# Optimization experiments

Measured on AMD Instinct MI355X. Metric: run time of the kernel, lower is better.

The kernel has to match this reference:

```python
import math
import jax, jax.numpy as jnp
from jax import lax

D_MODEL = 1024
BATCH = 8
SEQ = 2048
DEPTH = 2
DEC_BATCH = 128
DEC_SEQ = 1
PAST_LEN = 16384

H_RET = 4
DK_RET = 128
DV_RET = 256
H_GDN = 4
DK_GDN = 128
DV_GDN = 256
CONV_W = 4
H_X = 4
HD_X = 256
N_MEM = 256
D_FF = 2816
CHUNK = 64
ROPE_BASE = 10000.0
EPS = 1e-6

RET_QK = H_RET * DK_RET
RET_V = H_RET * DV_RET
GDN_QK = H_GDN * DK_GDN
GDN_V = H_GDN * DV_GDN
CONV_DIM = 2 * GDN_QK + GDN_V
X_W = H_X * HD_X
_W_IN_SIZES = (RET_QK, RET_QK, RET_V, RET_V, CONV_DIM, GDN_V, H_GDN, H_GDN, X_W, 3 * D_MODEL)
W_IN_DIM = sum(_W_IN_SIZES)
W_IN_SPLITS = tuple(sum(_W_IN_SIZES[:i]) for i in range(1, len(_W_IN_SIZES)))


def rms_norm(x, gain=None):
    xf = x.astype(jnp.float32)
    y = xf * lax.rsqrt(jnp.mean(xf * xf, axis=-1, keepdims=True) + EPS)
    if gain is not None:
        y = y * gain.astype(jnp.float32)
    return y.astype(x.dtype)


def l2_normalize(x):
    return x * lax.rsqrt(jnp.sum(x * x, axis=-1, keepdims=True) + EPS)


def swiglu(x, w_in, w_out):
    gate, up = jnp.split(x @ w_in, 2, axis=-1)
    return (jax.nn.silu(gate) * up) @ w_out


def rotary(x, pos):
    half = x.shape[-1] // 2
    inv_freq = ROPE_BASE ** (-jnp.arange(half, dtype=jnp.float32) / half)
    ang = pos.astype(jnp.float32)[:, None] * inv_freq[None, :]
    cos = jnp.cos(ang)[:, None, :]
    sin = jnp.sin(ang)[:, None, :]
    x1, x2 = x[..., :half], x[..., half:]
    return jnp.concatenate([x1 * cos - x2 * sin, x1 * sin + x2 * cos], axis=-1)


def heads_first(t):
    return jnp.swapaxes(t, 1, 2)


def chunk_decay_scan(q, k, v, g, beta, s0):
    b_, h_, L, dk = q.shape
    dv = v.shape[-1]
    c = min(CHUNK, L)
    n = -(-L // c)
    pad = n * c - L
    if pad:
        q, k, v = (jnp.pad(t, ((0, 0), (0, 0), (0, pad), (0, 0))) for t in (q, k, v))
        g = jnp.pad(g, ((0, 0), (0, 0), (0, pad)))
        if beta is not None:
            beta = jnp.pad(beta, ((0, 0), (0, 0), (0, pad)))
    q, k, v = (t.reshape(b_, h_, n, c, t.shape[-1]) for t in (q, k, v))
    b = jnp.cumsum(g.reshape(b_, h_, n, c), axis=-1)
    causal = jnp.tril(jnp.ones((c, c), dtype=bool))
    decay = jnp.exp(jnp.where(causal, b[..., :, None] - b[..., None, :], -jnp.inf))
    attn = jnp.einsum('bhncd,bhnmd->bhncm', q, k) * decay
    q_dec = q * jnp.exp(b)[..., None]
    k_dec = k * jnp.exp(b[..., -1:] - b)[..., None]
    chunk_decay = jnp.exp(b[..., -1])
    if beta is None:
        xs = (q_dec, k_dec, v, attn, chunk_decay)
    else:
        beta = beta.reshape(b_, h_, n, c)[..., None]
        k_beta = k * beta
        strict = jnp.tril(jnp.ones((c, c), dtype=bool), -1)
        a = jnp.where(strict, jnp.einsum('bhncd,bhnmd->bhncm', k_beta, k) * decay, 0.0)
        rhs = jnp.concatenate([v * beta, k_beta * jnp.exp(b)[..., None]], axis=-1)
        sol = lax.linalg.triangular_solve(a, rhs, left_side=True, lower=True, unit_diagonal=True)
        xs = (q_dec, k_dec, sol[..., :dv], attn, chunk_decay, sol[..., dv:])
    xs = tuple(jnp.moveaxis(t, 2, 0) for t in xs)

    def step(s, inp):
        q_c, k_c, u_c, a_c, d_c = inp[:5]
        v_new = u_c if beta is None else u_c - jnp.einsum('bhcd,bhde->bhce', inp[5], s)
        o_c = jnp.einsum('bhcd,bhde->bhce', q_c, s) + jnp.einsum('bhcm,bhme->bhce', a_c, v_new)
        s = s * d_c[..., None, None] + jnp.einsum('bhcd,bhce->bhde', k_c, v_new)
        return s, o_c

    s_fin, o = lax.scan(step, s0.astype(jnp.float32), xs)
    o = jnp.moveaxis(o, 0, 2).reshape(b_, h_, n * c, dv)[:, :, :L]
    return o, s_fin


def retention_branch(q_raw, k_raw, v_raw, g_raw, pos, s0):
    bsz, L, _ = q_raw.shape
    f32 = jnp.float32
    q = rotary(q_raw.astype(f32).reshape(bsz, L, H_RET, DK_RET), pos)
    k = rotary(k_raw.astype(f32).reshape(bsz, L, H_RET, DK_RET), pos) * DK_RET ** -0.5
    v = v_raw.astype(f32).reshape(bsz, L, H_RET, DV_RET)
    log_gamma = jnp.log1p(-jnp.exp2(-5.0 - jnp.arange(H_RET, dtype=f32)))
    g = jnp.broadcast_to(log_gamma[None, :, None], (bsz, H_RET, L))
    o, s = chunk_decay_scan(heads_first(q), heads_first(k), heads_first(v), g, None, s0)
    o = heads_first(rms_norm(o)).reshape(bsz, L, RET_V)
    return (jax.nn.silu(g_raw.astype(f32)) * o).astype(q_raw.dtype), s


def gated_delta_branch(qkv_raw, z_raw, a_raw, b_raw, conv_buf, conv_w, a_log, dt_bias, norm_w, s0):
    bsz, L, _ = qkv_raw.shape
    f32 = jnp.float32
    full = jnp.concatenate([conv_buf.astype(qkv_raw.dtype), qkv_raw], axis=1)
    conv = sum(full[:, j:j + L] * conv_w[j] for j in range(CONV_W))
    new_buf = full[:, L:]
    qkv = jax.nn.silu(conv.astype(f32))
    q, k, v = jnp.split(qkv, [GDN_QK, 2 * GDN_QK], axis=-1)
    q = l2_normalize(q.reshape(bsz, L, H_GDN, DK_GDN)) * DK_GDN ** -0.5
    k = l2_normalize(k.reshape(bsz, L, H_GDN, DK_GDN))
    v = v.reshape(bsz, L, H_GDN, DV_GDN)
    beta = jax.nn.sigmoid(b_raw.astype(f32))
    g = -jnp.exp(a_log.astype(f32)) * jax.nn.softplus(a_raw.astype(f32) + dt_bias.astype(f32))
    o, s = chunk_decay_scan(heads_first(q), heads_first(k), heads_first(v),
                            jnp.swapaxes(g, 1, 2), jnp.swapaxes(beta, 1, 2), s0)
    o = rms_norm(heads_first(o), norm_w)
    z = z_raw.astype(f32).reshape(bsz, L, H_GDN, DV_GDN)
    o = (o * jax.nn.silu(z)).reshape(bsz, L, GDN_V)
    return o.astype(qkv_raw.dtype), s, new_buf


def memory_attention(q_raw, mem_k, mem_v):
    bsz, L, _ = q_raw.shape
    q = q_raw.reshape(bsz, L, H_X, HD_X)
    s = jnp.einsum('blhd,bmhd->bhlm', q, mem_k.astype(q.dtype)).astype(jnp.float32) * HD_X ** -0.5
    prob = jax.nn.softmax(s, axis=-1).astype(q.dtype)
    o = jnp.einsum('bhlm,bmhd->blhd', prob, mem_v.astype(q.dtype))
    return o.reshape(bsz, L, X_W)


def token_mixing(xn, pos, mem_k, mem_v, s_ret, s_gdn, conv_buf, p):
    bsz, L, _ = xn.shape
    r_q, r_k, r_v, r_g, g_qkv, g_z, g_a, g_b, m_q, gates = jnp.split(xn @ p['w_in'], W_IN_SPLITS, axis=-1)
    o_ret, s_ret = retention_branch(r_q, r_k, r_v, r_g, pos, s_ret)
    o_gdn, s_gdn, conv_buf = gated_delta_branch(g_qkv, g_z, g_a, g_b, conv_buf, p['gdn_conv_w'],
                                                p['gdn_a_log'], p['gdn_dt_bias'], p['gdn_norm'], s_gdn)
    o_mem = memory_attention(m_q, mem_k, mem_v)
    gate = jax.nn.sigmoid(gates.astype(jnp.float32)).astype(xn.dtype).reshape(bsz, L, 3, D_MODEL)
    merged = (gate[:, :, 0] * (o_ret @ p['w_branch_ret'])
              + gate[:, :, 1] * (o_gdn @ p['w_branch_gdn'])
              + gate[:, :, 2] * (o_mem @ p['w_branch_mem']))
    return merged @ p['w_out'], s_ret, s_gdn, conv_buf


def decoder_layer(x, pos, mem_k, mem_v, s_ret, s_gdn, conv_buf, p):
    h = x + 0.5 * rms_norm(swiglu(rms_norm(x, p['n_ffn1_pre']), p['ffn1_w_in'], p['ffn1_w_out']), p['n_ffn1_post'])
    m, s_ret, s_gdn, conv_buf = token_mixing(rms_norm(h, p['n_mix_pre']), pos, mem_k, mem_v,
                                             s_ret, s_gdn, conv_buf, p)
    h = h + rms_norm(m, p['n_mix_post'])
    h = h + 0.5 * rms_norm(swiglu(rms_norm(h, p['n_ffn2_pre']), p['ffn2_w_in'], p['ffn2_w_out']), p['n_ffn2_post'])
    return h, s_ret, s_gdn, conv_buf


def setup_inputs(seed: int = 0) -> dict:
    key = jax.random.key(seed)
    keys = iter(jax.random.split(key, 40))

    def nrm(shape, scale):
        return scale * jax.random.normal(next(keys), shape, jnp.float32)

    def gain(width=D_MODEL):
        return 1.0 + nrm((DEPTH, width), 0.02)

    a_log = jnp.log(jax.random.uniform(next(keys), (DEPTH, H_GDN), jnp.float32, 1.0, 16.0))
    dt = jnp.exp(jax.random.uniform(next(keys), (DEPTH, H_GDN), jnp.float32, math.log(1e-3), math.log(1e-1)))
    dt_bias = dt + jnp.log(-jnp.expm1(-dt))
    return {
        'x_prompt': nrm((BATCH, SEQ, D_MODEL), 1.0),
        'x_sample': nrm((DEC_BATCH, DEC_SEQ, D_MODEL), 1.0),
        'mem_prompt': nrm((BATCH, N_MEM, D_MODEL), 1.0),
        'state_ret': nrm((DEPTH, DEC_BATCH, H_RET, DK_RET, DV_RET), 0.5),
        'state_gdn': nrm((DEPTH, DEC_BATCH, H_GDN, DK_GDN, DV_GDN), 0.5),
        'state_conv': nrm((DEPTH, DEC_BATCH, CONV_W - 1, CONV_DIM), 1.0),
        'cache_mem_k': nrm((DEPTH, DEC_BATCH, N_MEM, H_X, HD_X), 1.0),
        'cache_mem_v': nrm((DEPTH, DEC_BATCH, N_MEM, H_X, HD_X), 1.0),
        'norm_ffn1_pre': gain(),
        'norm_ffn1_post': gain(),
        'ffn1_w_in': nrm((DEPTH, D_MODEL, 2 * D_FF), D_MODEL ** -0.5),
        'ffn1_w_out': nrm((DEPTH, D_FF, D_MODEL), D_FF ** -0.5),
        'norm_mix_pre': gain(),
        'norm_mix_post': gain(),
        'w_in': nrm((DEPTH, D_MODEL, W_IN_DIM), D_MODEL ** -0.5),
        'gdn_conv_w': nrm((DEPTH, CONV_W, CONV_DIM), 0.5),
        'gdn_a_log': a_log,
        'gdn_dt_bias': dt_bias,
        'gdn_norm': gain(DV_GDN),
        'norm_mem': gain(),
        'w_mem_k': nrm((DEPTH, D_MODEL, X_W), D_MODEL ** -0.5),
        'w_mem_v': nrm((DEPTH, D_MODEL, X_W), D_MODEL ** -0.5),
        'w_branch_ret': nrm((DEPTH, RET_V, D_MODEL), RET_V ** -0.5),
        'w_branch_gdn': nrm((DEPTH, GDN_V, D_MODEL), GDN_V ** -0.5),
        'w_branch_mem': nrm((DEPTH, X_W, D_MODEL), X_W ** -0.5),
        'w_out': nrm((DEPTH, D_MODEL, D_MODEL), D_MODEL ** -0.5),
        'norm_ffn2_pre': gain(),
        'norm_ffn2_post': gain(),
        'ffn2_w_in': nrm((DEPTH, D_MODEL, 2 * D_FF), D_MODEL ** -0.5),
        'ffn2_w_out': nrm((DEPTH, D_FF, D_MODEL), D_FF ** -0.5),
    }


def reference(x_prompt, x_sample, mem_prompt, state_ret, state_gdn, state_conv, cache_mem_k, cache_mem_v,
              norm_ffn1_pre, norm_ffn1_post, ffn1_w_in, ffn1_w_out, norm_mix_pre, norm_mix_post, w_in,
              gdn_conv_w, gdn_a_log, gdn_dt_bias, gdn_norm, norm_mem, w_mem_k, w_mem_v,
              w_branch_ret, w_branch_gdn, w_branch_mem, w_out, norm_ffn2_pre, norm_ffn2_post,
              ffn2_w_in, ffn2_w_out):
    f32 = jnp.float32
    dt = x_prompt.dtype
    bp, sp = x_prompt.shape[0], x_prompt.shape[1]
    ss = x_sample.shape[1]
    pos_prompt = jnp.arange(sp)
    pos_sample = PAST_LEN + jnp.arange(ss)
    hp, hs = x_prompt, x_sample
    ret_p, gdn_p, conv_p, mk_p, mv_p, ret_s, gdn_s, conv_s = ([] for _ in range(8))
    for l in range(DEPTH):
        p = dict(n_ffn1_pre=norm_ffn1_pre[l], n_ffn1_post=norm_ffn1_post[l],
                 ffn1_w_in=ffn1_w_in[l], ffn1_w_out=ffn1_w_out[l],
                 n_mix_pre=norm_mix_pre[l], n_mix_post=norm_mix_post[l], w_in=w_in[l],
                 gdn_conv_w=gdn_conv_w[l], gdn_a_log=gdn_a_log[l], gdn_dt_bias=gdn_dt_bias[l],
                 gdn_norm=gdn_norm[l], w_branch_ret=w_branch_ret[l], w_branch_gdn=w_branch_gdn[l],
# ... rest of the reference not shown
```

## Files before the change

kernel.hip:

```cpp
#include <hip/hip_runtime.h>
#include <cstdio>
#include <cstdint>

#define LAS __attribute__((address_space(3)))
#define GAS __attribute__((address_space(1)))
typedef unsigned short bf16_t;
typedef short bf16x8 __attribute__((ext_vector_type(8)));
typedef short bf16x4 __attribute__((ext_vector_type(4)));
typedef float f32x4 __attribute__((ext_vector_type(4)));
typedef float f32x2 __attribute__((ext_vector_type(2)));
typedef unsigned u32x4 __attribute__((ext_vector_type(4)));
typedef unsigned u32x2 __attribute__((ext_vector_type(2)));
typedef __bf16 bf16x2_t __attribute__((ext_vector_type(2)));
typedef GAS unsigned gu32;

constexpr int D = 1024, SEQ = 2048, NB = 8, MP = NB * SEQ, MS = 128, MREAL = MP + MS, MPAD = 16640;
constexpr int DFF = 2816, NFFI = 2 * DFF, NWIN = 10240, WIN_RAW = 10248;
constexpr int NH = 4, DK = 128, DV = 256, CH = 64, NCH = SEQ / CH, NMEM = 256, CONVD = 2048;
constexpr int PC_RQ = 0, PC_RK = 512, PC_RV = 1024, PC_RG = 2048, PC_GQKV = 3072, PC_GZ = 5120, PC_MQ = 6144, PC_GATE = 7168;
constexpr float EPS = 1e-6f;
constexpr int PAST_LEN = 16384;

__device__ __forceinline__ unsigned f2bf(float f) { unsigned u = __builtin_bit_cast(unsigned, f); return (u + 0x7fffu + ((u >> 16) & 1u)) >> 16; }
__device__ __forceinline__ float bf2f(unsigned b) { return __builtin_bit_cast(float, b << 16); }
// ... 676 lines not shown
        const u32x2 lo = *(const LAS u32x2*)(wst + i * 136 + 32 * s + 4 * g), hi = *(const LAS u32x2*)(wst + i * 136 + 32 * s + 16 + 4 * g);
        *(u32x4*)(gch + GCH_W + ((i >> 4) * 4 + s) * 1024 + ((i & 15) + 16 * g) * 16) = (u32x4){lo.x, lo.y, hi.x, hi.y}; }
    __syncthreads();
}

__device__ __forceinline__ void mem_attn_unit(const Frame& F, int l, int u) {
    const int lane = F.lane, wv = F.wave, c = lane & 15, g = lane >> 4;
    const int bh = u >> 4, qb = u & 15, b = bh >> 2, h = bh & 3, mq = b * SEQ + qb * 128 + wv * 16;
    bf16x8 Qf[8]; { const unsigned qo = ((unsigned)(mq + c) * NWIN + PC_MQ + h * 256) * 2u;
#pragma unroll
        for (int s = 0; s < 8; ++s) Qf[s] = ldnat(F.PROJ(), qo, s, g); }
    asm volatile("s_waitcnt vmcnt(0)" ::: "memory");
    const unsigned char* kf = (const unsigned char*)F.MK() + ((((size_t)l * NB + b) * NH + h) << 17) + lane * 16;
    const unsigned char* vf = (const unsigned char*)F.MVT() + ((((size_t)l * NB + b) * NH + h) << 17) + lane * 16;
    LAS unsigned char* ring = F.lds;
#define ATT_DMA(ch_) do { const unsigned char* src_ = ((ch_) < 4 ? kf + (ch_) * 32768 : vf + ((ch_) - 4) * 32768); LAS unsigned char* dst_ = ring + ((ch_) % 3) * 32768; \
        _Pragma("unroll") for (int k_ = 0; k_ < 4; ++k_) __builtin_amdgcn_global_load_lds((const unsigned*)(src_ + (wv + 8 * k_) * 1024), (LAS unsigned*)(dst_ + (wv + 8 * k_) * 1024), 16, 0, 0); } while (0)
#define ATT_WAIT(n_) do { if ((n_) == 4) asm volatile("s_waitcnt vmcnt(4)" ::: "memory"); else if ((n_) == 8) asm volatile("s_waitcnt vmcnt(8)" ::: "memory"); else asm volatile("s_waitcnt vmcnt(12)" ::: "memory"); \
        __builtin_amdgcn_s_barrier(); asm volatile("" ::: "memory"); } while (0)
    ATT_DMA(0); ATT_DMA(1);
    f32x4 sacc[16]; bf16x8 Pf[8]; float inv = 1.f;
    bf16_t* obase = F.OBR() + 2 * OBR_STRIDE; const unsigned oo = ((unsigned)(mq + c) * D + h * 256 + 4 * g) * 2u;
#pragma unroll
    for (int ch = 0; ch < 8; ++ch) {
        ATT_WAIT((ch + 1 < 8 ? 4 : 0) + (ch - 1 >= 4 ? 4 : 0) + (ch - 2 >= 4 ? 4 : 0));
        if (ch + 2 < 8) ATT_DMA(ch + 2);
        const LAS unsigned char* Bq = ring + (ch % 3) * 32768 + lane * 16;
        if (ch < 4) {
#pragma unroll
            for (int k4 = 0; k4 < 4; ++k4) { f32x4 a0 = (f32x4){0.f, 0.f, 0.f, 0.f};
#pragma unroll
                for (int s = 0; s < 8; ++s) a0 = MFMA16(*(const LAS bf16x8*)(Bq + (k4 * 8 + s) * 1024), Qf[s], a0);
                sacc[4 * ch + k4] = a0; }
            if (ch == 3) {
                float mx = -3.0e38f;
#pragma unroll
                for (int kt = 0; kt < 16; ++kt)
#pragma unroll
                    for (int r = 0; r < 4; ++r) mx = fmaxf(mx, sacc[kt][r]);
                mx = fmaxf(mx, __shfl_xor(mx, 16)); mx = fmaxf(mx, __shfl_xor(mx, 32));
                float sum = 0.f; const float sc = 0.0625f * 1.4426950408889634f;
#pragma unroll
                for (int kt = 0; kt < 16; ++kt)
#pragma unroll
                    for (int r = 0; r < 4; ++r) { const float p = __builtin_amdgcn_exp2f((sacc[kt][r] - mx) * sc); sacc[kt][r] = p; sum += p; }
                sum += __shfl_xor(sum, 16); sum += __shfl_xor(sum, 32);
                inv = 1.f / sum;
#pragma unroll
                for (int ks = 0; ks < 8; ++ks) Pf[ks] = pack8(sacc[2 * ks], sacc[2 * ks + 1]);
            }
        } else {
#pragma unroll
            for (int e4 = 0; e4 < 4; ++e4) { f32x4 a0 = (f32x4){0.f, 0.f, 0.f, 0.f}; const int et = 4 * (ch - 4) + e4;
#pragma unroll
                for (int ks = 0; ks < 8; ++ks) a0 = MFMA16(*(const LAS bf16x8*)(Bq + (e4 * 8 + ks) * 1024), Pf[ks], a0);
                u32x2 w; w.x = pk2(a0[0] * inv, a0[1] * inv); w.y = pk2(a0[2] * inv, a0[3] * inv);
                *(u32x2*)((char*)obase + (oo + 32u * et)) = w; }
        }
        asm volatile("" ::: "memory");
    }
    asm volatile("s_waitcnt lgkmcnt(0)" ::: "memory"); __builtin_amdgcn_s_barrier(); asm volatile("" ::: "memory");
#undef ATT_DMA
#undef ATT_WAIT
}

template <bool GDN> __device__ __forceinline__ void scan_bh(const Frame& F, int l, int bh) {
    const int lane = F.lane, wv = F.wave, c = lane & 15, g = lane >> 4, b = bh >> 2, h = bh & 3, e0 = 32 * wv;
    constexpr int CHB = GDN ? GCH_BYTES : RCH_BYTES, NBLK = CHB / 1024, OQD = GDN ? GCH_QD : RCH_QD, OATT = GDN ? GCH_ATT : RCH_ATT, OKDT = GDN ? GCH_KDT : RCH_KDT, LBUF = 57344;
    const unsigned char* chb = (GDN ? F.GCH() : F.RCH()) + (size_t)(bh * 32) * CHB + lane * 16;
    LAS unsigned char* lbuf = F.lds;
    LAS float* ssq = (LAS float*)(F.lds + 2 * LBUF);
    const float lg = log1pf(-exp2f(-5.0f - (float)h)); const float dch_ret = fexp(lg * 64.f);
    f32x4 S[8][2];
#pragma unroll
    for (int t = 0; t < 8; ++t) { S[t][0] = (f32x4){0.f, 0.f, 0.f, 0.f}; S[t][1] = (f32x4){0.f, 0.f, 0.f, 0.f}; }
    const int colg = (GDN ? PC_GZ : PC_RG) + h * DV;
    bf16_t* obr = F.OBR() + (GDN ? OBR_STRIDE : 0); const bf16_t* PROJp = F.PROJ();
    f32x4 gn[2]; gn[0] = (f32x4){1.f, 1.f, 1.f, 1.f}; gn[1] = gn[0];
    if (GDN) { gn[0] = *(const f32x4*)(F.A->in[18] + l * DV + e0 + 4 * g); gn[1] = *(const f32x4*)(F.A->in[18] + l * DV + e0 + 16 + 4 * g); }
#define SCAN_STAGE(n_, bi_) do { _Pragma("unroll") for (int k_ = 0; k_ < (NBLK + 7) / 8; ++k_) { const int kb_ = wv + 8 * k_; if (kb_ < NBLK) \
        __builtin_amdgcn_global_load_lds((const unsigned*)(chb + (size_t)(n_) * CHB + kb_ * 1024), (LAS unsigned*)(lbuf + (bi_) * LBUF + kb_ * 1024), 16, 0, 0); } } while (0)
#define LFRAG(off_) (*(const LAS bf16x8*)(Bq + (off_)))
#define RAW_BAR() do { asm volatile("s_waitcnt lgkmcnt(0)" ::: "memory"); __builtin_amdgcn_s_barrier(); asm volatile("" ::: "memory"); } while (0)
#define LOAD_GATES(dst_, n_) do { unsigned m0o_ = (unsigned)(b * SEQ + (n_) * CH + c); asm volatile("" : "+v"(m0o_)); const unsigned pb_ = (m0o_ * NWIN + colg + e0 + 4 * g) * 2u; \
        _Pragma("unroll") for (int rt_ = 0; rt_ < 4; ++rt_) { dst_[rt_][0] = *(const u32x2*)((const char*)PROJp + (pb_ + (unsigned)(16 * rt_) * NWIN * 2u)); dst_[rt_][1] = *(const u32x2*)((const char*)PROJp + (pb_ + (unsigned)(16 * rt_) * NWIN * 2u + 32u)); } } while (0)
    u32x2 gw[4][2];
    SCAN_STAGE(0, 0);
    LOAD_GATES(gw, 0);
    asm volatile("s_waitcnt vmcnt(0)" ::: "memory"); RAW_BAR();
    for (int n = 0; n < NCH; ++n) {
        unsigned ci = (unsigned)(bh * 32 + n); asm volatile("" : "+v"(ci) :: "memory");
        const int m0 = b * SEQ + n * CH, buf = n & 1;
        const LAS unsigned char* Bq = lbuf + buf * LBUF + lane * 16;
        f32x4 vn[4][2]; bf16x8 Vb[2][2];
        if (GDN) {
            const float* up = F.GUT() + (size_t)(bh * 32 + n) * 16384 + (2 * wv) * 1024 + lane * 4;
#pragma unroll
            for (int rt = 0; rt < 4; ++rt) { vn[rt][0] = *(const f32x4*)(up + rt * 256); vn[rt][1] = *(const f32x4*)(up + 1024 + rt * 256); }
        } else {
            const unsigned char* vp = F.RVT() + (size_t)(bh * 32 + n) * 32768 + (2 * wv) * 2048 + lane * 16;
#pragma unroll
            for (int s = 0; s < 2; ++s) { Vb[s][0] = *(const bf16x8*)(vp + s * 1024); Vb[s][1] = *(const bf16x8*)(vp + 2048 + s * 1024); }
        }
        float dch = dch_ret;
        if (GDN) { unsigned dci = (unsigned)(bh * 32 + n) * 4u + (unsigned)(lane & 0) ; asm volatile("" : "+v"(dci)); dch = *(const float*)((const char*)F.GDCH() + dci); }
        CBAR();
        u32x2 gwn[4][2];
#define ISSUE_NEXT() do { if (n + 1 < NCH) { SCAN_STAGE(n + 1, buf ^ 1); CBAR(); LOAD_GATES(gwn, n + 1); } else { _Pragma("unroll") for (int rt_ = 0; rt_ < 4; ++rt_) { gwn[rt_][0] = gw[rt_][0]; gwn[rt_][1] = gw[rt_][1]; } } CBAR(); } while (0)
        bf16x8 Sb[4][2];
#pragma unroll
        for (int s = 0; s < 4; ++s) { Sb[s][0] = pack8(S[2 * s][0], S[2 * s + 1][0]); Sb[s][1] = pack8(S[2 * s][1], S[2 * s + 1][1]); }
        if (GDN) {
#pragma unroll
            for (int rt = 0; rt < 4; ++rt) { f32x4 p0 = (f32x4){0.f, 0.f, 0.f, 0.f}, p1 = p0;
#pragma unroll
                for (int s = 0; s < 4; ++s) { const bf16x8 A = LFRAG(GCH_W + (rt * 4 + s) * 1024); p0 = MFMA16(A, Sb[s][0], p0); p1 = MFMA16(A, Sb[s][1], p1); }
                vn[rt][0] -= p0; vn[rt][1] -= p1; if (rt & 1) CBAR(); }
#pragma unroll
            for (int s = 0; s < 2; ++s) { Vb[s][0] = pack8(vn[2 * s][0], vn[2 * s + 1][0]); Vb[s][1] = pack8(vn[2 * s][1], vn[2 * s + 1][1]); }
            CBAR();
            ISSUE_NEXT();
        }
        f32x4 OT[4][2];
#pragma unroll
        for (int rt = 0; rt < 4; ++rt) { f32x4 o0 = (f32x4){0.f, 0.f, 0.f, 0.f}, o1 = o0;
#pragma unroll
            for (int s = 0; s < 4; ++s) { const bf16x8 Bf = LFRAG(OQD + (rt * 4 + s) * 1024); o0 = MFMA16(Sb[s][0], Bf, o0); o1 = MFMA16(Sb[s][1], Bf, o1); }
            OT[rt][0] = o0; OT[rt][1] = o1; if (rt & 1) CBAR(); }
#pragma unroll
        for (int rt = 0; rt < 4; ++rt) { f32x4 o0 = OT[rt][0], o1 = OT[rt][1];
#pragma unroll
            for (int s = 0; s < 2; ++s) { const bf16x8 Bf = LFRAG(OATT + (rt * 2 + s) * 1024); o0 = MFMA16(Vb[s][0], Bf, o0); o1 = MFMA16(Vb[s][1], Bf, o1); }
            OT[rt][0] = o0; OT[rt][1] = o1; }
        CBAR();
        if (!GDN) ISSUE_NEXT();
#undef ISSUE_NEXT
#pragma unroll
        for (int t = 0; t < 8; ++t) { f32x4 s0 = S[t][0] * dch, s1 = S[t][1] * dch;
#pragma unroll
            for (int s = 0; s < 2; ++s) { const bf16x8 A = LFRAG(OKDT + (t * 2 + s) * 1024); s0 = MFMA16(A, Vb[s][0], s0); s1 = MFMA16(A, Vb[s][1], s1); }
            S[t][0] = s0; S[t][1] = s1; if ((t & 3) == 3) CBAR(); }
#pragma unroll
        for (int rt = 0; rt < 4; ++rt) { float q = 0.f;
#pragma unroll
            for (int r = 0; r < 4; ++r) q += OT[rt][0][r] * OT[rt][0][r] + OT[rt][1][r] * OT[rt][1][r];
            q += __shfl_xor(q, 16); q += __shfl_xor(q, 32);
            if (g == 0) ssq[(buf * 8 + wv) * 64 + 16 * rt + c] = q; }
        RAW_BAR();
        {   unsigned m0o = (unsigned)(m0 + c); asm volatile("" : "+v"(m0o));
            const unsigned ob = (m0o * D + h * DV + e0 + 4 * g) * 2u;
#pragma unroll
            for (int rt = 0; rt < 4; ++rt) { float tot = 0.f;
#pragma unroll
                for (int w = 0; w < 8; ++w) tot += ssq[(buf * 8 + w) * 64 + 16 * rt + c];
                const float rstd = 1.f / sqrtf(tot * (1.f / DV) + EPS);
#pragma unroll
                for (int cb = 0; cb < 2; ++cb) { const u32x2 gq = gw[rt][cb]; const f32x4 o = OT[rt][cb] * rstd;
                    const float r0 = o[0] * siluf_(bf2f(gq.x & 0xffffu)) * gn[cb][0], r1 = o[1] * siluf_(bf2f(gq.x >> 16)) * gn[cb][1], r2 = o[2] * siluf_(bf2f(gq.y & 0xffffu)) * gn[cb][2], r3 = o[3] * siluf_(bf2f(gq.y >> 16)) * gn[cb][3];
                    u32x2 w2; w2.x = pk2(r0, r1); w2.y = pk2(r2, r3);
                    *(u32x2*)((char*)obr + (ob + (unsigned)(16 * rt) * D * 2u + 32u * cb)) = w2; } } }
#pragma unroll
        for (int rt = 0; rt < 4; ++rt) { gw[rt][0] = gwn[rt][0]; gw[rt][1] = gwn[rt][1]; }
        asm volatile("s_waitcnt vmcnt(8)" ::: "memory"); RAW_BAR();
    }
#undef RAW_BAR
#undef LOAD_GATES
#undef SCAN_STAGE
#undef LFRAG
    float* so = F.out + (GDN ? O_SGP : O_SRP) + ((size_t)(l * NB + b) * NH + h) * (size_t)(DK * DV);
    unsigned sbo = (unsigned)((4 * g) * DV + e0 + c) * 4u; asm volatile("" : "+v"(sbo));
#pragma unroll
    for (int t = 0; t < 8; ++t)
#pragma unroll
        for (int cb = 0; cb < 2; ++cb)
#pragma unroll
            for (int r = 0; r < 4; ++r) *(float*)((char*)so + (sbo + (unsigned)((16 * t + r) * DV + 16 * cb) * 4u)) = S[t][cb][r];
}

template <bool GDN> __device__ __forceinline__ void sample_step(const Frame& F, int l, int item) {
    const int tid = F.tid, lane = F.lane, wv = F.wave, s = item >> 2, h = item & 3; const size_t m = (size_t)(MP + s);
    LAS float* qv = (LAS float*)F.lds;
    LAS float* kv = qv + 128;
    LAS float* vv = qv + 256;
    LAS float* sc = qv + 512;
    LAS float* partq = qv + 1024;
    LAS float* partk = partq + 2048;
    float dec, beta_ = 1.f;
    if (GDN) {
        const int C = (tid < 256) ? 1024 + h * DV + tid : (tid < 384) ? 512 + h * DK + (tid - 256) : h * DK + (tid - 384);
        const float* cbp = F.A->in[5] + ((size_t)(l * MS + s) * 3) * CONVD + C; const float* cw = F.A->in[15] + (size_t)l * 4 * CONVD + C;
        const float c0 = cbp[0], c1 = cbp[CONVD], c2 = cbp[2 * CONVD], rw = bf2f(F.PROJ()[m * NWIN + PC_GQKV + C]);
        const float val = siluf_(c0 * cw[0] + c1 * cw[CONVD] + c2 * cw[2 * CONVD] + rw * cw[3 * CONVD]);
        float* cvo = F.out + O_CVS + ((size_t)(l * MS + s) * 3) * CONVD + C; cvo[0] = c1; cvo[CONVD] = c2; cvo[2 * CONVD] = rw;
        if (tid < 256) vv[tid] = val; else if (tid < 384) kv[tid - 256] = val; else qv[tid - 384] = val;
        __syncthreads();
        if (wv < 2) { LAS float* p = (wv == 0) ? qv : kv; const float a = p[lane], bq = p[lane + 64]; const float ss = wave_sum(a * a + bq * bq);
            if (lane == 0) sc[wv] = (wv == 0) ? 0.08838834764831845f / sqrtf(ss + EPS) : 1.f / sqrtf(ss + EPS); }
        __syncthreads();
        const float rq = sc[0], rk = sc[1];
        __syncthreads();
        if (tid < 128) { qv[tid] *= rq; kv[tid] *= rk; }
        const float a = F.AB()[m * 8 + h], bb = F.AB()[m * 8 + 4 + h]; const float x = a + F.A->in[17][l * 4 + h]; const float sp = fmaxf(x, 0.f) + log1pf(expf(-fabsf(x)));
        dec = expf(-expf(F.A->in[16][l * 4 + h]) * sp); beta_ = 1.f / (1.f + expf(-bb));
    } else {
        if (tid < 64) { const int d = tid; const bf16_t* qrow = F.PROJ() + m * NWIN + PC_RQ + h * DK; const bf16_t* krow = F.PROJ() + m * NWIN + PC_RK + h * DK;
            const float cs = F.COS()[2048 * 64 + d], sn = F.SIN()[2048 * 64 + d]; const float q1 = bf2f(qrow[d]), q2 = bf2f(qrow[d + 64]), k1 = bf2f(krow[d]), k2 = bf2f(krow[d + 64]);
            qv[d] = q1 * cs - q2 * sn; qv[d + 64] = q1 * sn + q2 * cs; kv[d] = (k1 * cs - k2 * sn) * 0.08838834764831845f; kv[d + 64] = (k1 * sn + k2 * cs) * 0.08838834764831845f; }
        else if (tid < 320) vv[tid - 64] = bf2f(F.PROJ()[m * NWIN + PC_RV + h * DV + (tid - 64)]);
        dec = 1.f - exp2f(-5.0f - (float)h);
    }
    __syncthreads();
    float qk = 0.f;
#pragma unroll 8
    for (int d = 0; d < 128; ++d) qk += qv[d] * kv[d];
    const int e4 = lane * 4, dq = wv;
    const size_t sofs = ((size_t)(l * MS + s) * NH + h) * (size_t)(DK * DV);
    const float* S0 = F.A->in[GDN ? 4 : 3] + sofs + (size_t)(16 * dq) * DV + e4;
    f32x4 st[16]; f32x4 aq = (f32x4){0.f, 0.f, 0.f, 0.f}, ak = aq;
#pragma unroll
    for (int i = 0; i < 16; ++i) st[i] = *(const f32x4*)(S0 + (size_t)i * DV);
#pragma unroll
    for (int i = 0; i < 16; ++i) { aq += st[i] * qv[16 * dq + i]; if (GDN) ak += st[i] * kv[16 * dq + i]; }
    *(LAS f32x4*)(partq + dq * 256 + e4) = aq; if (GDN) *(LAS f32x4*)(partk + dq * 256 + e4) = ak;
    __syncthreads();
    f32x4 qS = (f32x4){0.f, 0.f, 0.f, 0.f}, kS = qS;
#pragma unroll
    for (int w = 0; w < 8; ++w) { qS += *(const LAS f32x4*)(partq + w * 256 + e4); if (GDN) kS += *(const LAS f32x4*)(partk + w * 256 + e4); }
    const f32x4 v4 = *(const LAS f32x4*)(vv + e4);
    const f32x4 vnew = GDN ? (v4 - kS * dec) * beta_ : v4;
    const f32x4 o = qS * dec + vnew * qk;
    float* S1 = F.out + (GDN ? O_SGS : O_SRS) + sofs + (size_t)(16 * dq) * DV + e4;
#pragma unroll
    for (int i = 0; i < 16; ++i) *(f32x4*)(S1 + (size_t)i * DV) = st[i] * dec + vnew * kv[16 * dq + i];
    const float ssq = wave_sum((o.x * o.x + o.y * o.y) + (o.z * o.z + o.w * o.w));
    if (dq == 0) { const float rstd = 1.f / sqrtf(ssq * (1.f / DV) + EPS); const bf16_t* gp = F.PROJ() + m * NWIN + (GDN ? PC_GZ : PC_RG) + h * DV + e4; float r4[4];
#pragma unroll
        for (int j = 0; j < 4; ++j) { float gate = siluf_(bf2f(gp[j])); if (GDN) gate *= F.A->in[18][l * DV + e4 + j]; r4[j] = o[j] * rstd * gate; }
        u32x2 w; w.x = pk2(r4[0], r4[1]); w.y = pk2(r4[2], r4[3]);
        *(u32x2*)(F.OBR() + (GDN ? OBR_STRIDE : 0) + m * D + h * DV + e4) = w; }
    __syncthreads();
}
__device__ __forceinline__ void sample_attn(const Frame& F, int l, int item) {
    const int tid = F.tid, lane = F.lane, wv = F.wave, s = item >> 2, h = item & 3; const size_t m = (size_t)(MP + s);
    LAS float* scs = (LAS float*)F.lds;
    LAS float* part = scs + 512;
    LAS float* sinv = scs + 256;
    f32x4 q4; { const u32x2 qw = *(const u32x2*)(F.PROJ() + m * NWIN + PC_MQ + h * 256 + lane * 4); q4 = (f32x4){bf2f(qw.x & 0xffffu), bf2f(qw.x >> 16), bf2f(qw.y & 0xffffu), bf2f(qw.y >> 16)}; }
    const float* Kb = F.A->in[6] + (((size_t)(l * MS + s) * NMEM) * NH + h) * 256 + lane * 4;
    const float* Vb = F.A->in[7] + (((size_t)(l * MS + s) * NMEM) * NH + h) * 256 + lane * 4;
    float myscore = 0.f;
#pragma unroll
    for (int k8 = 0; k8 < 4; ++k8) { f32x4 kk[8];
#pragma unroll
        for (int j = 0; j < 8; ++j) kk[j] = *(const f32x4*)(Kb + (size_t)(32 * wv + 8 * k8 + j) * (NH * 256));
#pragma unroll
        for (int j = 0; j < 8; ++j) { const float d = wave_sum((kk[j].x * q4.x + kk[j].y * q4.y) + (kk[j].z * q4.z + kk[j].w * q4.w)); if (lane == 8 * k8 + j) myscore = d; } }
    if (lane < 32) scs[32 * wv + lane] = myscore * 0.0625f;
    __syncthreads();
    if (wv == 0) { const f32x4 s4 = *(const LAS f32x4*)(scs + 4 * lane); float mx = fmaxf(fmaxf(s4.x, s4.y), fmaxf(s4.z, s4.w));
#pragma unroll
        for (int o = 1; o < 64; o <<= 1) mx = fmaxf(mx, __shfl_xor(mx, o));
        const f32x4 p = (f32x4){fexp(s4.x - mx), fexp(s4.y - mx), fexp(s4.z - mx), fexp(s4.w - mx)}; const float sum = wave_sum((p.x + p.y) + (p.z + p.w));
        *(LAS f32x4*)(scs + 4 * lane) = p; if (lane == 0) sinv[0] = 1.f / sum; }
    __syncthreads();
    f32x4 acc = (f32x4){0.f, 0.f, 0.f, 0.f};
#pragma unroll
    for (int k8 = 0; k8 < 4; ++k8) { f32x4 vv[8];
#pragma unroll
        for (int j = 0; j < 8; ++j) vv[j] = *(const f32x4*)(Vb + (size_t)(32 * wv + 8 * k8 + j) * (NH * 256));
#pragma unroll
        for (int j = 0; j < 8; ++j) acc += vv[j] * scs[32 * wv + 8 * k8 + j]; }
    *(LAS f32x4*)(part + wv * 256 + lane * 4) = acc;
    __syncthreads();
    if (wv == 0) { f32x4 o = (f32x4){0.f, 0.f, 0.f, 0.f};
#pragma unroll
        for (int w = 0; w < 8; ++w) o += *(const LAS f32x4*)(part + w * 256 + lane * 4);
        o = o * sinv[0]; u32x2 w2; w2.x = pk2(o.x, o.y); w2.y = pk2(o.z, o.w);
        *(u32x2*)(F.OBR() + 2 * OBR_STRIDE + m * D + h * 256 + lane * 4) = w2; }
    __syncthreads();
}

struct SEpiF32 { static constexpr int NBF = 1, NSEG = 1; float* C;
    __device__ __forceinline__ int brow(int st, int) const { return 16 * st; }
    __device__ __forceinline__ void fold(f32x4 (&tot)[1], const f32x4 (&acc)[1], int, int, int, int) const { tot[0] = acc[0]; }
    __device__ __forceinline__ void store(const f32x4 (&tot)[1], int row, int st, int g) const { *(f32x4*)(C + (size_t)row * D + 16 * st + 4 * g) = tot[0]; } };
struct SEpiBf16 { static constexpr int NBF = 1, NSEG = 1; bf16_t* O; int ldc;
    __device__ __forceinline__ int brow(int st, int) const { return 16 * st; }
    __device__ __forceinline__ void fold(f32x4 (&tot)[1], const f32x4 (&acc)[1], int, int, int, int) const { tot[0] = acc[0]; }
    __device__ __forceinline__ void store(const f32x4 (&tot)[1], int row, int st, int g) const { u32x2 w; w.x = pk2(tot[0][0], tot[0][1]); w.y = pk2(tot[0][2], tot[0][3]); *(u32x2*)(O + (size_t)row * ldc + 16 * st + 4 * g) = w; } };
struct SEpiSwiGLU { static constexpr int NBF = 2, NSEG = 1; bf16_t* O;
    __device__ __forceinline__ int brow(int st, int bfi) const { return (st >> 3) * 256 + (st & 7) * 16 + 128 * bfi; }
    __device__ __forceinline__ void fold(f32x4 (&tot)[2], const f32x4 (&acc)[2], int, int, int, int) const { tot[0] = acc[0]; tot[1] = acc[1]; }
    __device__ __forceinline__ void store(const f32x4 (&tot)[2], int row, int st, int g) const { float r[4];
#pragma unroll
        for (int j = 0; j < 4; ++j) r[j] = siluf_(tot[0][j]) * tot[1][j];
        u32x2 w; w.x = pk2(r[0], r[1]); w.y = pk2(r[2], r[3]); *(u32x2*)(O + (size_t)row * DFF + 16 * st + 4 * g) = w; } };
struct SEpiBranch { static constexpr int NBF = 1, NSEG = 3; bf16_t* O; const bf16_t* proj;
    __device__ __forceinline__ int brow(int st, int) const { return 16 * st; }
    __device__ __forceinline__ void fold(f32x4 (&tot)[1], const f32x4 (&acc)[1], int seg, int row, int st, int g) const {
        const u32x2 gw = *(const u32x2*)(proj + (size_t)row * NWIN + PC_GATE + seg * D + 16 * st + 4 * g);
        const f32x4 gt = (f32x4){sigmoidf_(bf2f(gw.x & 0xffffu)), sigmoidf_(bf2f(gw.x >> 16)), sigmoidf_(bf2f(gw.y & 0xffffu)), sigmoidf_(bf2f(gw.y >> 16))};
        tot[0] = (seg == 0) ? gt * acc[0] : tot[0] + gt * acc[0]; }
    __device__ __forceinline__ void store(const f32x4 (&tot)[1], int row, int st, int g) const { u32x2 w; w.x = pk2(tot[0][0], tot[0][1]); w.y = pk2(tot[0][2], tot[0][3]); *(u32x2*)(O + (size_t)row * D + 16 * st + 4 * g) = w; } };
template <class EpiS> __device__ __forceinline__ void small_gemm(const Frame& F, const bf16_t* A, size_t aseg, const bf16_t* Bt, size_t bseg, int K, int nstrips, int first, int count, const EpiS& E) {
    const int j = (F.bid - first + F.G) % F.G; if (j >= count) return;
    const int lane = F.lane, wv = F.wave, c = lane & 15, g = lane >> 4, row = MP + 16 * wv + c;
    for (int st = j; st < nstrips; st += count) {
        f32x4 tot[EpiS::NBF];
#pragma unroll
        for (int seg = 0; seg < EpiS::NSEG; ++seg) {
            f32x4 acc[EpiS::NBF];
#pragma unroll
            for (int q = 0; q < EpiS::NBF; ++q) acc[q] = (f32x4){0.f, 0.f, 0.f, 0.f};
            const char* ap = (const char*)(A + seg * aseg); unsigned ao = ((unsigned)row * K + 8 * g) * 2u; asm volatile("" : "+v"(ao));
            const char* bp = (const char*)(Bt + seg * bseg); unsigned bo[EpiS::NBF];
#pragma unroll
            for (int q = 0; q < EpiS::NBF; ++q) { bo[q] = ((unsigned)(E.brow(st, q) + c) * K + 8 * g) * 2u; asm volatile("" : "+v"(bo[q])); }
            for (int k0 = 0; k0 < K; k0 += 256) {
                bf16x8 af[8], bfr[EpiS::NBF][8];
#pragma unroll
                for (int s = 0; s < 8; ++s) { af[s] = *(const bf16x8*)(ap + (ao + (unsigned)(k0 + 32 * s) * 2u));
#pragma unroll
                    for (int q = 0; q < EpiS::NBF; ++q) bfr[q][s] = *(const bf16x8*)(bp + (bo[q] + (unsigned)(k0 + 32 * s) * 2u)); }
#pragma unroll
                for (int s = 0; s < 8; ++s)
#pragma unroll
                    for (int q = 0; q < EpiS::NBF; ++q) acc[q] = MFMA16(bfr[q][s], af[s], acc[q]);
            }
            E.fold(tot, acc, seg, row, st, g);
        }
        E.store(tot, row, st, g);
    }
}

#ifndef EN_SITES
#define EN_SITES 0x7ff
#endif
#define SITE(k) ((EN_SITES >> (k)) & 1)
#ifndef EN_PP
#define EN_PP 0xf
#endif
#ifndef EN_SP
#define EN_SP 0x1f
#endif
#define PP(k) ((EN_PP >> (k)) & 1)
#define SP(k) ((EN_SP >> (k)) & 1)
constexpr int NPHASE = 26;
__global__ void __launch_bounds__(NWAVES * 64, 2) fwd(Args args) {
    extern __shared__ __attribute__((aligned(16))) unsigned char lds_raw[];
    Frame F;
    F.lds = (LAS unsigned char*)lds_raw; F.tid = threadIdx.x; F.lane = F.tid & 63; F.wave = __builtin_amdgcn_readfirstlane(F.tid >> 6); F.G = gridDim.x; F.bid = blockIdx.x;
    F.A = &args; F.out = args.out; F.ws = args.ws; unsigned char* ws = args.ws;
    volatile LAS unsigned* MISC = (volatile LAS unsigned*)(F.lds + MISC_OFF);
    for (int u = F.tid; u < (LDS_BYTES - RING_BYTES) / 4; u += NWAVES * 64) ((LAS unsigned*)(F.lds + RING_BYTES))[u] = 0u;
    __syncthreads();
    const int lo = args.ph_lo, hi = args.ph_hi, sel = args.sel;
    XcdBarrier bar; bar.bar = (unsigned*)(ws + WS_CTL) + CW_BAR; bar.x = 0; bar.st = nullptr;
    if (hi - lo > 1) bar = xcd_barrier_post((unsigned*)(ws + WS_CTL) + CW_BAR, MISC + 8);
#define IN(k) (lo <= (k) && (k) < hi)
#define SITE_FRAME() Frame Fp = F; { int t_ = F.tid, b_ = F.bid; asm volatile("" : "+v"(t_), "+s"(b_)); Fp.tid = t_; Fp.lane = t_ & 63; Fp.wave = __builtin_amdgcn_readfirstlane(t_ >> 6); Fp.bid = b_; } const int bid = Fp.bid
#define SEAM(k) do { if (IN(k) && IN((k) + 1)) xcd_barrier(bar); } while (0)
    const int G = F.G;

    if (SITE(0) && IN(0)) { SITE_FRAME(); p0_prologue(Fp); SEAM(0); }
    if (SITE(1) && IN(1)) { SITE_FRAME();
        pg8::Gemm g{F.MEMN(), (const bf16_t*)(ws + WS_WMKV), D}; pg8::GroupAOrder S; S.init(NB * NMEM, 4096, D, G, bid); S.grp = 8; S.astride = (size_t)NB * NMEM * D * 2;
        pg8::EpiMemKV E{F.out + O_MKP, F.out + O_MVP, F.MK(), F.MVT()};
        pg8::gemm_phase<pg8::EpiMemKV, pg8::GroupAOrder, false, true>(Fp.lds, g, S, E, Fp.tid);
        SEAM(1);
    }
    for (int l = 0; l < 2; ++l) {
        const int base = 2 + 12 * l; unsigned char* wl = ws + WS_W0 + (size_t)l * WS_WL;
        for (int half = 0; half < 2; ++half) {
            const int pb = base + 9 * half;
            if (SITE(2) && IN(pb)) { SITE_FRAME();
                pg8::Gemm g{F.XN(), (const bf16_t*)(wl + (half ? OFF_W2I : OFF_W1I)), D}; pg8::StaticOrder S; S.init(MP, NFFI, D, G, bid);
                pg8::EpiSwiGLU E{F.ACT()};
                pg8::gemm_phase<pg8::EpiSwiGLU, pg8::StaticOrder, true, true>(Fp.lds, g, S, E, Fp.tid);
                { SEpiSwiGLU SE{F.ACT()}; small_gemm(Fp, g.A, 0, g.Bt, 0, D, DFF / 16, G / 2, G / 2, SE); }
                SEAM(pb);
            }
            if (SITE(3) && IN(pb + 1)) { SITE_FRAME();
                pg8::Gemm g{F.ACT(), (const bf16_t*)(wl + (half ? OFF_W2O : OFF_W1O)), DFF}; pg8::StaticOrder S; S.init(MP, D, DFF, G, bid);
                pg8::EpiF32 E{F.TMP(), D};
                pg8::gemm_phase<pg8::EpiF32, pg8::StaticOrder, true, true>(Fp.lds, g, S, E, Fp.tid);
                { SEpiF32 SE{F.TMP()}; small_gemm(Fp, g.A, 0, g.Bt, 0, DFF, D / 16, 0, D / 16, SE); }
                SEAM(pb + 1);
            }
            if (SITE(4) && IN(pb + 2)) { SITE_FRAME();
                NormArgs na; na.tmp = F.TMP(); na.scale = 0.5f; na.first = 0;
                if (half == 0) { na.gpost = F.A->in[9] + l * D; na.gpre = F.A->in[12] + l * D; na.wab = F.WAB() + (size_t)l * 8 * D; na.fin = 0; }
                else { na.gpost = F.A->in[27] + l * D; na.gpre = F.A->in[8] + (l == 0 ? D : 0); na.wab = nullptr; na.fin = (l == 1); }
                norm_phase(Fp, na);
                SEAM(pb + 2);
            }
            if (half == 0) {
                if (SITE(5) && IN(base + 3)) { SITE_FRAME();
                    pg8::Gemm g{F.XN(), (const bf16_t*)(wl + OFF_WIN), D}; pg8::StaticOrder S; S.init(MP, NWIN, D, G, bid);
                    pg8::EpiBf16 E{F.PROJ(), NWIN};
                    pg8::gemm_phase<pg8::EpiBf16, pg8::StaticOrder, true, true>(Fp.lds, g, S, E, Fp.tid);
                    { SEpiBf16 SE{F.PROJ(), NWIN}; small_gemm(Fp, g.A, 0, g.Bt, 0, D, NWIN / 16, 0, G, SE); }
                    SEAM(base + 3);
                }
                if (SITE(6) && IN(base + 4)) { SITE_FRAME();
                    if (PP(0) && (sel & 1)) for (int ci = bid; ci < NB * NH * NCH; ci += G) gdn_prep(Fp, l, ci);
                    if (PP(1) && (sel & 2)) for (int ci = bid; ci < NB * NH * NCH; ci += G) ret_prep(Fp, ci);
                    if (PP(2) && (sel & 4)) { const int xcd = bid & 7, slot = bid >> 3, per = G >> 3;
                        if ((G & 7) == 0) { for (int ux = slot; ux < 64; ux += per) mem_attn_unit(Fp, l, (xcd * 4 + (ux >> 4)) * 16 + (ux & 15)); }
                        else for (int u = bid; u < NB * NH * 16; u += G) mem_attn_unit(Fp, l, u); }
                    if (PP(3) && bid < NB) { for (int i = Fp.tid; i < 3 * CONVD; i += NWAVES * 64) { const int j = i / CONVD, C = i % CONVD;
                        F.out[O_CVP + ((size_t)(l * NB + bid) * 3 + j) * CONVD + C] = bf2f(F.PROJ()[(size_t)(bid * SEQ + SEQ - 3 + j) * NWIN + PC_GQKV + C]); } }
                    SEAM(base + 4);
                }
                if (SITE(7) && IN(base + 5)) { SITE_FRAME();
                    if (bid < 32) { if (SP(0) && (sel & 8)) scan_bh<false>(Fp, l, bid); }
                    else if (bid < 64) { if (SP(1) && (sel & 8)) scan_bh<true>(Fp, l, bid - 32); }
                    else { const int nw = G - 64;
                        if (SP(2) && (sel & 16)) for (int it = bid - 64; it < MS * NH; it += nw) sample_step<true>(Fp, l, it);
                        if (SP(3) && (sel & 16)) for (int it = bid - 64; it < MS * NH; it += nw) sample_step<false>(Fp, l, it);
                        if (SP(4) && (sel & 32)) for (int it = bid - 64; it < MS * NH; it += nw) sample_attn(Fp, l, it); }
                    SEAM(base + 5);
                }
                if (SITE(8) && IN(base + 6)) { SITE_FRAME();
                    pg8::Gemm g{F.OBR(), (const bf16_t*)(wl + OFF_WBR), D}; pg8::SegOrder S; S.init(MP, D, D, G, bid); S.nseg = 3; S.aseg = OBR_STRIDE * 2; S.bseg = (size_t)D * D * 2;
                    pg8::EpiBranch E{F.MERGED(), F.PROJ()};
                    pg8::gemm_phase<pg8::EpiBranch, pg8::SegOrder, true, true>(Fp.lds, g, S, E, Fp.tid);
                    { SEpiBranch SE{F.MERGED(), F.PROJ()}; small_gemm(Fp, g.A, OBR_STRIDE, g.Bt, (size_t)D * D, D, D / 16, 0, D / 16, SE); }
                    SEAM(base + 6);
                }
                if (SITE(9) && IN(base + 7)) { SITE_FRAME();
                    pg8::Gemm g{F.MERGED(), (const bf16_t*)(wl + OFF_WO), D}; pg8::StaticOrder S; S.init(MP, D, D, G, bid);
                    pg8::EpiF32 E{F.TMP(), D};
                    pg8::gemm_phase<pg8::EpiF32, pg8::StaticOrder, true, true>(Fp.lds, g, S, E, Fp.tid);
                    { SEpiF32 SE{F.TMP()}; small_gemm(Fp, g.A, 0, g.Bt, 0, D, D / 16, 0, D / 16, SE); }
                    SEAM(base + 7);
                }
                if (SITE(10) && IN(base + 8)) { SITE_FRAME();
                    NormArgs na; na.tmp = F.TMP(); na.scale = 1.0f; na.first = 0; na.gpost = F.A->in[13] + l * D; na.gpre = F.A->in[26] + l * D; na.wab = nullptr; na.fin = 0;
                    norm_phase(Fp, na);
                    SEAM(base + 8);
                }
            }
        }
    }
#undef IN
#undef SEAM
}

extern "C" void kernel_launch(void* const* d_in, const int* in_sizes, int n_in, void* d_out, int out_size, void* d_ws, size_t ws_size, hipStream_t stream) {
    static int grid = 0;
    if (grid == 0) {
        if (n_in != 30 || (size_t)out_size != O_END || ws_size < WS_END) { fprintf(stderr, "kernel_launch: unexpected shapes: n_in %d out %d ws %zu (need %zu)\n", n_in, out_size, ws_size, (size_t)WS_END); grid = -1; return; }
        int dev = 0, cus = 0, per_cu = 0;
        if (hipGetDevice(&dev) != hipSuccess || hipDeviceGetAttribute(&cus, hipDeviceAttributeMultiprocessorCount, dev) != hipSuccess) { grid = -1; return; }
        if (hipFuncSetAttribute((const void*)fwd, hipFuncAttributeMaxDynamicSharedMemorySize, LDS_BYTES) != hipSuccess) { fprintf(stderr, "kernel_launch: hipFuncSetAttribute failed\n"); grid = -1; return; }
        if (hipOccupancyMaxActiveBlocksPerMultiprocessor(&per_cu, (const void*)fwd, NWAVES * 64, LDS_BYTES) != hipSuccess || per_cu < 1) { fprintf(stderr, "kernel_launch: occupancy query reports %d\n", per_cu); }
        (void)hipGetLastError();
        grid = cus;
        if (grid < 64) { fprintf(stderr, "kernel_launch: needs >= 64 CUs\n"); grid = -1; return; }
    }
    if (grid < 0) return;
    if (hipMemsetAsync((char*)d_ws + WS_CTL, 0, CTL_ZERO_BYTES, stream) != hipSuccess) return;
    Args a{};
    for (int i = 0; i < 30; ++i) a.in[i] = (const float*)d_in[i];
    a.out = (float*)d_out; a.ws = (unsigned char*)d_ws;
#ifndef MK_ONE_LAUNCH
#define MK_ONE_LAUNCH 1
#endif
    a.sel = 0xff; a.pad = 0;
#ifndef PROBE_PH
#define PROBE_PH -1
#endif
#ifndef PROBE_SEL
#define PROBE_SEL 0xff
#endif
    if (MK_ONE_LAUNCH) { a.ph_lo = 0; a.ph_hi = NPHASE; hipLaunchKernelGGL(fwd, dim3(grid), dim3(NWAVES * 64), LDS_BYTES, stream, a); }
    else for (int p = 0; p < NPHASE; ++p) { a.ph_lo = p; a.ph_hi = p + 1; a.sel = 0xff; hipLaunchKernelGGL(fwd, dim3(grid), dim3(NWAVES * 64), LDS_BYTES, stream, a);
        if (PROBE_PH >= 0 && (p == PROBE_PH || (PROBE_PH >= 2 && p == PROBE_PH + 12))) { a.sel = PROBE_SEL; hipLaunchKernelGGL(fwd, dim3(grid), dim3(NWAVES * 64), LDS_BYTES, stream, a); } }
}
```

Baseline: 4.043 ms.

## Split-K small sample GEMM across waves with LDS reduction and fragment reuse

The small decode-sample GEMM used to give each wave its own 16 rows and run the full K loop alone, reloading every B strip per wave. Now the K dimension is split four ways across wave pairs. Each wave covers 64 rows (4 A tiles) against the same B fragment, so B loads are reused across the tiles, and K is a template constant so the loop can be fully unrolled. Partial sums are reduced through LDS behind two block barriers per strip, which adds sync and LDS traffic in exchange for shorter per-wave K loops and fewer redundant weight loads.

```diff
diff --git a/kernel.hip b/kernel.hip
--- a/kernel.hip
+++ b/kernel.hip
@@ -1002,34 +1002,62 @@
         const f32x4 gt = (f32x4){sigmoidf_(bf2f(gw.x & 0xffffu)), sigmoidf_(bf2f(gw.x >> 16)), sigmoidf_(bf2f(gw.y & 0xffffu)), sigmoidf_(bf2f(gw.y >> 16))};
         tot[0] = (seg == 0) ? gt * acc[0] : tot[0] + gt * acc[0]; }
     __device__ __forceinline__ void store(const f32x4 (&tot)[1], int row, int st, int g) const { u32x2 w; w.x = pk2(tot[0][0], tot[0][1]); w.y = pk2(tot[0][2], tot[0][3]); *(u32x2*)(O + (size_t)row * D + 16 * st + 4 * g) = w; } };
-template <class EpiS> __device__ __forceinline__ void small_gemm(const Frame& F, const bf16_t* A, size_t aseg, const bf16_t* Bt, size_t bseg, int K, int nstrips, int first, int count, const EpiS& E) {
+template <int K, class EpiS> __device__ __forceinline__ void small_gemm(const Frame& F, const bf16_t* A, size_t aseg, const bf16_t* Bt, size_t bseg, int nstrips, int first, int count, const EpiS& E) {
     const int j = (F.bid - first + F.G) % F.G; if (j >= count) return;
-    const int lane = F.lane, wv = F.wave, c = lane & 15, g = lane >> 4, row = MP + 16 * wv + c;
+    constexpr int NBF = EpiS::NBF, KQ = K / 4, NKS = KQ / 32, BATCH = (NBF == 2) ? 4 : 8;
+    const int lane = F.lane, wv = F.wave, c = lane & 15, g = lane >> 4, rh = wv & 1, kq = wv >> 1;
+    LAS f32x4* red = (LAS f32x4*)F.lds;
     for (int st = j; st < nstrips; st += count) {
-        f32x4 tot[EpiS::NBF];
+        f32x4 tot[NBF][4];
 #pragma unroll
         for (int seg = 0; seg < EpiS::NSEG; ++seg) {
-            f32x4 acc[EpiS::NBF];
-#pragma unroll
-            for (int q = 0; q < EpiS::NBF; ++q) acc[q] = (f32x4){0.f, 0.f, 0.f, 0.f};
-            const char* ap = (const char*)(A + seg * aseg); unsigned ao = ((unsigned)row * K + 8 * g) * 2u; asm volatile("" : "+v"(ao));
-            const char* bp = (const char*)(Bt + seg * bseg); unsigned bo[EpiS::NBF];
-#pragma unroll
-            for (int q = 0; q < EpiS::NBF; ++q) { bo[q] = ((unsigned)(E.brow(st, q) + c) * K + 8 * g) * 2u; asm volatile("" : "+v"(bo[q])); }
-            for (int k0 = 0; k0 < K; k0 += 256) {
-                bf16x8 af[8], bfr[EpiS::NBF][8];
-#pragma unroll
-                for (int s = 0; s < 8; ++s) { af[s] = *(const bf16x8*)(ap + (ao + (unsigned)(k0 + 32 * s) * 2u));
-#pragma unroll
-                    for (int q = 0; q < EpiS::NBF; ++q) bfr[q][s] = *(const bf16x8*)(bp + (bo[q] + (unsigned)(k0 + 32 * s) * 2u)); }
-#pragma unroll
-                for (int s = 0; s < 8; ++s)
-#pragma unroll
-                    for (int q = 0; q < EpiS::NBF; ++q) acc[q] = MFMA16(bfr[q][s], af[s], acc[q]);
+            f32x4 acc[NBF][4];
+#pragma unroll
+            for (int q = 0; q < NBF; ++q)
+#pragma unroll
+                for (int t = 0; t < 4; ++t) acc[q][t] = (f32x4){0.f, 0.f, 0.f, 0.f};
+            const char* ap = (const char*)(A + seg * aseg); unsigned ao = ((unsigned)(MP + rh * 64 + c) * K + kq * KQ + 8 * g) * 2u; asm volatile("" : "+v"(ao));
+            const char* bp = (const char*)(Bt + seg * bseg); unsigned bo[NBF];
+#pragma unroll
+            for (int q = 0; q < NBF; ++q) { bo[q] = ((unsigned)(E.brow(st, q) + c) * K + kq * KQ + 8 * g) * 2u; asm volatile("" : "+v"(bo[q])); }
+#pragma unroll
+            for (int ks0 = 0; ks0 < NKS; ks0 += BATCH) {
+                bf16x8 af[4][BATCH], bfr[NBF][BATCH];
+#pragma unroll
+                for (int s = 0; s < BATCH; ++s) if (ks0 + s < NKS) {
+#pragma unroll
+                    for (int q = 0; q < NBF; ++q) bfr[q][s] = *(const bf16x8*)(bp + (bo[q] + (unsigned)(ks0 + s) * 64u));
+#pragma unroll
+                    for (int t = 0; t < 4; ++t) af[t][s] = *(const bf16x8*)(ap + (ao + (unsigned)(t * 16 * K * 2) + (unsigned)(ks0 + s) * 64u)); }
+#pragma unroll
+                for (int s = 0; s < BATCH; ++s) if (ks0 + s < NKS) {
+#pragma unroll
+                    for (int q = 0; q < NBF; ++q)
+#pragma unroll
+                        for (int t = 0; t < 4; ++t) acc[q][t] = MFMA16(bfr[q][s], af[t][s], acc[q][t]); }
+                CBAR();
             }
-            E.fold(tot, acc, seg, row, st, g);
+#pragma unroll
+            for (int t = 0; t < 4; ++t) { f32x4 a1[NBF], t1[NBF];
+#pragma unroll
+                for (int q = 0; q < NBF; ++q) { a1[q] = acc[q][t]; t1[q] = tot[q][t]; }
+                E.fold(t1, a1, seg, MP + (rh * 4 + t) * 16 + c, st, g);
+#pragma unroll
+                for (int q = 0; q < NBF; ++q) tot[q][t] = t1[q]; }
         }
-        E.store(tot, row, st, g);
+#pragma unroll
+        for (int q = 0; q < NBF; ++q)
+#pragma unroll
+            for (int t = 0; t < 4; ++t) red[((q * 8 + wv) * 4 + t) * 64 + lane] = tot[q][t];
+        __syncthreads();
+        {   f32x4 fin[NBF];
+#pragma unroll
+            for (int q = 0; q < NBF; ++q) { f32x4 s4 = (f32x4){0.f, 0.f, 0.f, 0.f};
+#pragma unroll
+                for (int k2 = 0; k2 < 4; ++k2) s4 += red[((q * 8 + rh + 2 * k2) * 4 + kq) * 64 + lane];
+                fin[q] = s4; }
+            E.store(fin, MP + (rh * 4 + kq) * 16 + c, st, g); }
+        __syncthreads();
     }
 }
 
@@ -1077,14 +1105,14 @@
                 pg8::Gemm g{F.XN(), (const bf16_t*)(wl + (half ? OFF_W2I : OFF_W1I)), D}; pg8::StaticOrder S; S.init(MP, NFFI, D, G, bid);
                 pg8::EpiSwiGLU E{F.ACT()};
                 pg8::gemm_phase<pg8::EpiSwiGLU, pg8::StaticOrder, true, true>(Fp.lds, g, S, E, Fp.tid);
-                { SEpiSwiGLU SE{F.ACT()}; small_gemm(Fp, g.A, 0, g.Bt, 0, D, DFF / 16, G / 2, G / 2, SE); }
+                { SEpiSwiGLU SE{F.ACT()}; small_gemm<D>(Fp, g.A, 0, g.Bt, 0, DFF / 16, G / 2, G / 2, SE); }
                 SEAM(pb);
             }
             if (SITE(3) && IN(pb + 1)) { SITE_FRAME();
                 pg8::Gemm g{F.ACT(), (const bf16_t*)(wl + (half ? OFF_W2O : OFF_W1O)), DFF}; pg8::StaticOrder S; S.init(MP, D, DFF, G, bid);
                 pg8::EpiF32 E{F.TMP(), D};
                 pg8::gemm_phase<pg8::EpiF32, pg8::StaticOrder, true, true>(Fp.lds, g, S, E, Fp.tid);
-                { SEpiF32 SE{F.TMP()}; small_gemm(Fp, g.A, 0, g.Bt, 0, DFF, D / 16, 0, D / 16, SE); }
+                { SEpiF32 SE{F.TMP()}; small_gemm<DFF>(Fp, g.A, 0, g.Bt, 0, D / 16, 0, D / 16, SE); }
                 SEAM(pb + 1);
             }
             if (SITE(4) && IN(pb + 2)) { SITE_FRAME();
@@ -1099,7 +1127,7 @@
                     pg8::Gemm g{F.XN(), (const bf16_t*)(wl + OFF_WIN), D}; pg8::StaticOrder S; S.init(MP, NWIN, D, G, bid);
                     pg8::EpiBf16 E{F.PROJ(), NWIN};
                     pg8::gemm_phase<pg8::EpiBf16, pg8::StaticOrder, true, true>(Fp.lds, g, S, E, Fp.tid);
-                    { SEpiBf16 SE{F.PROJ(), NWIN}; small_gemm(Fp, g.A, 0, g.Bt, 0, D, NWIN / 16, 0, G, SE); }
+                    { SEpiBf16 SE{F.PROJ(), NWIN}; small_gemm<D>(Fp, g.A, 0, g.Bt, 0, NWIN / 16, 0, G, SE); }
                     SEAM(base + 3);
                 }
                 if (SITE(6) && IN(base + 4)) { SITE_FRAME();
@@ -1125,14 +1153,14 @@
                     pg8::Gemm g{F.OBR(), (const bf16_t*)(wl + OFF_WBR), D}; pg8::SegOrder S; S.init(MP, D, D, G, bid); S.nseg = 3; S.aseg = OBR_STRIDE * 2; S.bseg = (size_t)D * D * 2;
                     pg8::EpiBranch E{F.MERGED(), F.PROJ()};
                     pg8::gemm_phase<pg8::EpiBranch, pg8::SegOrder, true, true>(Fp.lds, g, S, E, Fp.tid);
-                    { SEpiBranch SE{F.MERGED(), F.PROJ()}; small_gemm(Fp, g.A, OBR_STRIDE, g.Bt, (size_t)D * D, D, D / 16, 0, D / 16, SE); }
+                    { SEpiBranch SE{F.MERGED(), F.PROJ()}; small_gemm<D>(Fp, g.A, OBR_STRIDE, g.Bt, (size_t)D * D, D / 16, 0, D / 16, SE); }
                     SEAM(base + 6);
                 }
                 if (SITE(9) && IN(base + 7)) { SITE_FRAME();
                     pg8::Gemm g{F.MERGED(), (const bf16_t*)(wl + OFF_WO), D}; pg8::StaticOrder S; S.init(MP, D, D, G, bid);
                     pg8::EpiF32 E{F.TMP(), D};
                     pg8::gemm_phase<pg8::EpiF32, pg8::StaticOrder, true, true>(Fp.lds, g, S, E, Fp.tid);
-                    { SEpiF32 SE{F.TMP()}; small_gemm(Fp, g.A, 0, g.Bt, 0, D, D / 16, 0, D / 16, SE); }
+                    { SEpiF32 SE{F.TMP()}; small_gemm<D>(Fp, g.A, 0, g.Bt, 0, D / 16, 0, D / 16, SE); }
                     SEAM(base + 7);
                 }
                 if (SITE(10) && IN(base + 8)) { SITE_FRAME();
```

Result: faster. 3.842 ms (-5.0%).
